# Kernel tuning notes

Hardware: AMD Instinct MI355X
Metric: run time of the kernel (lower is better)

Reference implementation:

```python
import math
import jax
import jax.numpy as jnp
from jax import lax

D_MODEL = 2048
BATCH = 2
SEQ = 8192
DEPTH = 4

N_MIXERS = 3
HEAD_DIM = 128
ROPE_THETA = 10000.0
NORM_EPS = 1e-6
D_FF = 4 * D_MODEL
BAND_BLOCK = 128

NSA_HEADS = D_MODEL // HEAD_DIM
NSA_KV_GROUPS = 4
NSA_REP = NSA_HEADS // NSA_KV_GROUPS
NSA_KV_WIDTH = NSA_KV_GROUPS * HEAD_DIM
CMP_BLOCK = 32
CMP_STRIDE = 16
CMP_HIDDEN = 4 * HEAD_DIM
SEL_BLOCK = 64
SEL_TOPK = 16
NSA_WINDOW = 512
NSA_Q_CHUNK = 64
FORCED_BONUS = 1e9
NSA_IN_WIDTH = NSA_HEADS * HEAD_DIM + 6 * NSA_KV_WIDTH + 3 * NSA_HEADS

DIL_HEADS = D_MODEL // HEAD_DIM
DIL_PATTERNS = ((128, 1), (512, 4), (2048, 16))
DIL_IN_WIDTH = len(DIL_PATTERNS) * 3 * DIL_HEADS * HEAD_DIM

D_RNN = 2688
RNN_BLOCKS = 16
RNN_BLOCK_DIM = D_RNN // RNN_BLOCKS
CONV_WIDTH = 4
LRU_C = 8.0


F32 = jnp.float32


def rmsnorm(x, gain):
    x32 = x.astype(F32)
    return x32 * lax.rsqrt(jnp.mean(x32 * x32, axis=-1, keepdims=True) + NORM_EPS) * gain.astype(F32)


def modulate(x, gain, shift, scale):
    return (rmsnorm(x, gain) * (1.0 + scale.astype(F32)) + shift.astype(F32)).astype(x.dtype)


def rope_tables(seq):
    inv_freq = ROPE_THETA ** (-jnp.arange(0, HEAD_DIM, 2, dtype=F32) / HEAD_DIM)
    ang = jnp.arange(seq, dtype=F32)[:, None] * inv_freq[None, :]
    return jnp.cos(ang), jnp.sin(ang)


def rope(t, cos, sin):
    t1, t2 = jnp.split(t, 2, axis=-1)
    return jnp.concatenate([t1 * cos - t2 * sin, t1 * sin + t2 * cos], axis=-1)


def banded_attention(q, k, v, window, block):
    q, k, v = q.astype(F32), k.astype(F32), v.astype(F32)
    N, G, R, L, dh = q.shape
    blk = min(block, L)
    nb = -(-L // blk)
    lp = nb * blk
    nw = -(-window // blk)
    q = jnp.pad(q, ((0, 0), (0, 0), (0, 0), (0, lp - L), (0, 0)))
    kv_pad = ((0, 0), (0, 0), (nw * blk, lp - L), (0, 0))
    kb = jnp.pad(k, kv_pad).reshape(N, G, nb + nw, blk, dh)
    vb = jnp.pad(v, kv_pad).reshape(N, G, nb + nw, blk, dh)
    kw = jnp.concatenate([kb[:, :, s:s + nb] for s in range(nw + 1)], axis=3)
    vw = jnp.concatenate([vb[:, :, s:s + nb] for s in range(nw + 1)], axis=3)
    qb = q.reshape(N, G, R, nb, blk, dh)
    s = jnp.einsum('ngrbqd,ngbkd->ngrbqk', qb, kw) / math.sqrt(dh)
    qpos = jnp.arange(nb)[:, None] * blk + jnp.arange(blk)[None, :]
    kpos = jnp.arange(nb)[:, None] * blk - nw * blk + jnp.arange((nw + 1) * blk)[None, :]
    diff = qpos[:, :, None] - kpos[:, None, :]
    mask = (diff >= 0) & (diff <= window) & (kpos[:, None, :] >= 0)
    s = jnp.where(mask, s, -jnp.inf)
    m = jnp.max(s, axis=-1, keepdims=True)
    p = jnp.exp(s - m)
    l = jnp.sum(p, axis=-1, keepdims=True)
    out = jnp.einsum('ngrbqk,ngbkd->ngrbqd', p, vw) / l
    lse = (m + jnp.log(l))[..., 0]
    out = out.reshape(N, G, R, lp, dh)[:, :, :, :L]
    lse = lse.reshape(N, G, R, lp)[:, :, :, :L]
    return out, lse


def nsa_mixer(h, w_in, cmp_pe, cmp_w1, cmp_w2, w_out, cos, sin):
    B, S, _ = h.shape
    G, R, dh = NSA_KV_GROUPS, NSA_REP, HEAD_DIM
    scale = 1.0 / math.sqrt(dh)
    hq = NSA_HEADS * dh
    proj = (h @ w_in).astype(F32)
    q = proj[..., :hq].reshape(B, S, G, R, dh).transpose(0, 2, 3, 1, 4)
    kv = proj[..., hq:hq + 6 * NSA_KV_WIDTH].reshape(B, S, 6, G, dh).transpose(2, 0, 3, 1, 4)
    k_cmp, v_cmp, k_sel, v_sel, k_win, v_win = kv[0], kv[1], kv[2], kv[3], kv[4], kv[5]
    gates = jax.nn.sigmoid(proj[..., hq + 6 * NSA_KV_WIDTH:]).reshape(B, S, G, R, 3)
    gates = gates.transpose(4, 0, 2, 3, 1)[..., None]
    q_rot = rope(q, cos, sin)
    k_sel = rope(k_sel, cos, sin)
    k_win = rope(k_win, cos, sin)

    ratio = CMP_BLOCK // CMP_STRIDE
    n_cmp = S // CMP_STRIDE - ratio + 1

    def compress(t, pe, w1, w2):
        pieces = t.reshape(B, G, S // CMP_STRIDE, CMP_STRIDE, dh)
        blocks = jnp.concatenate([pieces[:, :, j:j + n_cmp] for j in range(ratio)], axis=3) + pe.astype(F32)
        flat = blocks.reshape(B, G, n_cmp, CMP_BLOCK * dh)
        return jax.nn.gelu(flat @ w1.astype(F32)) @ w2.astype(F32)

    k_c = compress(k_cmp, cmp_pe[0], cmp_w1[0], cmp_w2[0])
    v_c = compress(v_cmp, cmp_pe[1], cmp_w1[1], cmp_w2[1])
    cmp_start = jnp.arange(n_cmp) * CMP_STRIDE
    cmp_end = cmp_start + CMP_BLOCK - 1

    n_sb = S // SEL_BLOCK
    n_top = min(SEL_TOPK, n_sb)
    sel_ids = jnp.arange(n_sb)
    sel_start = sel_ids * SEL_BLOCK
    overlap = ((cmp_start[:, None] < sel_start[None, :] + SEL_BLOCK)
               & (cmp_start[:, None] + CMP_BLOCK > sel_start[None, :])).astype(F32)
    k_sb = k_sel.reshape(B, G, n_sb, SEL_BLOCK, dh)
    v_sb = v_sel.reshape(B, G, n_sb, SEL_BLOCK, dh)
    gather_blocks = jax.vmap(jax.vmap(lambda blocks, ix: blocks[ix]))

    def chunk(ci):
        start = ci * NSA_Q_CHUNK
        qc = lax.dynamic_slice_in_dim(q, start, NSA_Q_CHUNK, axis=3)
        qrc = lax.dynamic_slice_in_dim(q_rot, start, NSA_Q_CHUNK, axis=3)
        t = start + jnp.arange(NSA_Q_CHUNK)
        s = jnp.einsum('bgrqd,bgnd->bgrqn', qc, k_c) * scale
        s = jnp.where(cmp_end[None, :] <= t[:, None], s, -jnp.inf)
        m = jnp.max(s, axis=-1, keepdims=True)
        m = jnp.where(jnp.isfinite(m), m, 0.0)
        p = jnp.exp(s - m)
        l = jnp.sum(p, axis=-1, keepdims=True)
        p = p / jnp.where(l > 0, l, 1.0)
        o_c = jnp.einsum('bgrqn,bgnd->bgrqd', p, v_c)
        imp = jnp.einsum('bgrqn,nj->bgqj', p, overlap)
        cur = t // SEL_BLOCK
        avail = sel_ids[None, :] <= cur[:, None]
        forced = (sel_ids[None, :] == 0) | (sel_ids[None, :] == cur[:, None]) | (sel_ids[None, :] == cur[:, None] - 1)
        score = jnp.where(avail, imp + FORCED_BONUS * forced, -jnp.inf)
        _, idx = lax.top_k(score, n_top)
        ks = gather_blocks(k_sb, idx)
        vs = gather_blocks(v_sb, idx)
        ss = jnp.einsum('bgrqd,bgqnkd->bgrqnk', qrc, ks) * scale
        kpos = idx[..., None] * SEL_BLOCK + jnp.arange(SEL_BLOCK)
        ok = kpos <= t[:, None, None]
        ss = jnp.where(ok[:, :, None], ss, -jnp.inf)
        ps = jax.nn.softmax(ss.reshape(ss.shape[:4] + (-1,)), axis=-1).reshape(ss.shape)
        o_s = jnp.einsum('bgrqnk,bgqnkd->bgrqd', ps, vs)
        return o_c, o_s

    o_cmp, o_sel = lax.map(chunk, jnp.arange(S // NSA_Q_CHUNK))
    o_cmp = jnp.moveaxis(o_cmp, 0, 3).reshape(B, G, R, S, dh)
    o_sel = jnp.moveaxis(o_sel, 0, 3).reshape(B, G, R, S, dh)
    o_win, _ = banded_attention(q_rot, k_win, v_win, NSA_WINDOW - 1, BAND_BLOCK)
    o = gates[0] * o_cmp + gates[1] * o_sel + gates[2] * o_win
    o = o.transpose(0, 3, 1, 2, 4).reshape(B, S, hq).astype(h.dtype)
    return o @ w_out


def dilated_mixer(h, w_in, w_out, cos, sin):
    B, S, _ = h.shape
    H, dh = DIL_HEADS, HEAD_DIM
    proj = (h @ w_in).astype(F32).reshape(B, S, len(DIL_PATTERNS), 3, H, dh).transpose(2, 3, 0, 4, 1, 5)
    outs, lses = [], []
    for g, (window, dil) in enumerate(DIL_PATTERNS):
        L = S // dil

        def to_residue(t):
            return t.reshape(B, H, L, dil, dh).transpose(0, 1, 3, 2, 4).reshape(B, H * dil, L, dh)

        q = to_residue(rope(proj[g, 0], cos, sin))[:, :, None]
        k = to_residue(rope(proj[g, 1], cos, sin))
        v = to_residue(proj[g, 2])
        o, lse = banded_attention(q, k, v, window // dil, BAND_BLOCK)
        outs.append(o.reshape(B, H, dil, L, dh).transpose(0, 1, 3, 2, 4).reshape(B, H, S, dh))
        lses.append(lse.reshape(B, H, dil, L).transpose(0, 1, 3, 2).reshape(B, H, S))
    wts = jax.nn.softmax(jnp.stack(lses), axis=0)[..., None]
    o = jnp.sum(wts * jnp.stack(outs), axis=0)
    o = o.transpose(0, 2, 1, 3).reshape(B, S, H * dh).astype(h.dtype)
    return o @ w_out


def rglru_mixer(h, w_in, conv_w, conv_b, w_gate, b_gate, lru_lambda, w_out):
    B, S, _ = h.shape
    proj = (h @ w_in).astype(F32)
    y = jax.nn.gelu(proj[..., :D_RNN])
    xr = proj[..., D_RNN:]
    xp = jnp.pad(xr, ((0, 0), (CONV_WIDTH - 1, 0), (0, 0)))
    x = conv_b.astype(F32) + xp[:, 0:S] * conv_w[0].astype(F32)
    for j in range(1, CONV_WIDTH):
        x = x + xp[:, j:j + S] * conv_w[j].astype(F32)
    xb = x.reshape(B, S, RNN_BLOCKS, RNN_BLOCK_DIM)
    gl = jnp.einsum('bsnc,gncd->gbsnd', xb, w_gate.astype(F32)).reshape(2, B, S, D_RNN)
    gl = gl + b_gate.astype(F32)[:, None, None, :]
    r = jax.nn.sigmoid(gl[0])
    i = jax.nn.sigmoid(gl[1])
    log_a = -LRU_C * r * jax.nn.softplus(-lru_lambda.astype(F32))
    a = jnp.exp(log_a)
    b = jnp.sqrt(-jnp.expm1(2.0 * log_a)) * (i * x)

    def combine(left, right):
        a1, b1 = left
        a2, b2 = right
        return a1 * a2, a2 * b1 + b2

    hs = lax.associative_scan(combine, (a, b), axis=1)[1]
    return (hs * y).astype(h.dtype) @ w_out


def sqrelu_mlp(h, w1, w2):
    return jnp.square(jax.nn.relu(h @ w1)) @ w2


def setup_inputs(seed: int = 0) -> dict:
    key = jax.random.key(seed)
    keys = iter(jax.random.split(key, 128))

    def normal(shape, scale):
        return jax.random.normal(next(keys), shape, F32) * scale

    D = D_MODEL
    inp = {'x': normal((BATCH, SEQ, D), 1.0), 'c': normal((BATCH, D), 1.0)}
    for li in range(DEPTH):
        p = 'l%d_' % li
        inp[p + 'w_ada'] = normal((D, 6 * D), 0.5 * D ** -0.5)
        inp[p + 'b_ada'] = normal((6 * D,), 0.02)
        inp[p + 'norm1'] = 1.0 + normal((D,), 0.02)
        kind = li % N_MIXERS
        if kind == 0:
            inp[p + 'w_in'] = normal((D, NSA_IN_WIDTH), D ** -0.5)
            inp[p + 'cmp_pe'] = normal((2, CMP_BLOCK, HEAD_DIM), 0.1)
            inp[p + 'cmp_w1'] = normal((2, CMP_BLOCK * HEAD_DIM, CMP_HIDDEN), (CMP_BLOCK * HEAD_DIM) ** -0.5)
            inp[p + 'cmp_w2'] = normal((2, CMP_HIDDEN, HEAD_DIM), CMP_HIDDEN ** -0.5)
            inp[p + 'w_out'] = normal((NSA_HEADS * HEAD_DIM, D), (NSA_HEADS * HEAD_DIM) ** -0.5)
        elif kind == 1:
            inp[p + 'w_in'] = normal((D, DIL_IN_WIDTH), D ** -0.5)
# ... rest of the reference not shown
```

## Files before the change

kernel.hip:

```cpp
#include <hip/hip_runtime.h>
#include <cstdio>
#include <cstdint>

#define GAS __attribute__((address_space(1)))
#define LAS __attribute__((address_space(3)))
typedef unsigned short bf16;
typedef float f32x4 __attribute__((ext_vector_type(4)));
typedef float f32x2 __attribute__((ext_vector_type(2)));
typedef unsigned u32x4 __attribute__((ext_vector_type(4)));
typedef unsigned u32x2 __attribute__((ext_vector_type(2)));
#define LDS_WAIT() asm volatile("s_waitcnt lgkmcnt(0)" ::: "memory")
__device__ __forceinline__ int fresh_s(int v) { asm volatile("" : "+s"(v)); return v; }
__device__ __forceinline__ int lane_id_asm() { int l; asm volatile("v_mbcnt_lo_u32_b32 %0, -1, 0\n\tv_mbcnt_hi_u32_b32 %0, -1, %0" : "=v"(l)); return l; }

namespace pg8 {
#define PG8_LAS __attribute__((address_space(3)))
typedef unsigned short bf16_t;
typedef short bf16x8 __attribute__((ext_vector_type(8)));
constexpr int BM = 256, BK = 64, HALF = 128, HTB = HALF * BK * 2, STAGE_BYTES = 8 * HTB, NXCD = 8, WGM = 8;
__host__ __device__ __forceinline__ int lds_byte(int r, int c) { const int st = (r >> 4) * 2 + (c >> 5), rr = r & 15, cc = c & 31, ob = rr * 64 + cc * 2; return st * 1024 + (ob ^ (((ob >> 9) & 1) << 5)); }
__host__ __device__ __forceinline__ void stage_rc(int b, int& R, int& C) { const int st = b / 1024, sb = b % 1024, swz = sb ^ (((sb >> 9) & 1) << 5); R = (st >> 1) * 16 + swz / 64; C = (st & 1) * 32 + (swz % 64) / 2; }
__host__ __device__ __forceinline__ int perm32(int rho) { const int n = rho >> 4, i = rho & 15; return 8 * (i >> 2) + 4 * n + (i & 3); }
struct Unit { int pm, pn; };
struct Gemm { const bf16_t* A; const bf16_t* Bt; int M, N, K; int dshA, dshB; };
// ... 406 lines not shown
    const float* xin32; const bf16* xin16; bf16* out; const float* gate;
    __device__ __forceinline__ void operator()(const f32x4 (&acc)[2][2][4][2], const pg8::Unit& u, int wr, int wc, int fr, int fq) const {
        const int row0 = u.pm * 256 + wr * 64 + fr, cl = wc * 32 + 8 * fq, b = (u.pm * 256) >> 13;
        f32x4 g0[2], g1[2];
#pragma unroll
        for (int bj = 0; bj < 2; ++bj) { const float* gp = gate + (size_t)b * 12288 + u.pn * 256 + bj * 128 + cl; g0[bj] = *(const f32x4*)gp; g1[bj] = *(const f32x4*)(gp + 4); }
#pragma unroll
        for (int ai = 0; ai < 2; ++ai) {
            f32x4 x0[4][2], x1[4][2];
#pragma unroll
            for (int m = 0; m < 4; ++m)
#pragma unroll
                for (int bj = 0; bj < 2; ++bj) { const size_t o = (size_t)(row0 + ai * 128 + m * 16) * D + u.pn * 256 + bj * 128 + cl;
                    if (xin32) { x0[m][bj] = *(const f32x4*)(xin32 + o); x1[m][bj] = *(const f32x4*)(xin32 + o + 4); }
                    else { const u32x4 w = *(const u32x4*)(xin16 + o); x0[m][bj] = (f32x4){lo_bf(w.x), hi_bf(w.x), lo_bf(w.y), hi_bf(w.y)}; x1[m][bj] = (f32x4){lo_bf(w.z), hi_bf(w.z), lo_bf(w.w), hi_bf(w.w)}; } }
#pragma unroll
            for (int m = 0; m < 4; ++m)
#pragma unroll
                for (int bj = 0; bj < 2; ++bj) store8_bf16(out + (size_t)(row0 + ai * 128 + m * 16) * D + u.pn * 256 + bj * 128 + cl, x0[m][bj] + g0[bj] * acc[ai][bj][m][0], x1[m][bj] + g1[bj] * acc[ai][bj][m][1]);
        }
    }
};
struct EpiRgGate {
    static constexpr bool PERM = true, AFTER_DRAIN = false;
    const bf16* X; const float *bgate, *LSP; unsigned* AB;
    __device__ __forceinline__ void operator()(const f32x4 (&acc)[2][2][4][2], const pg8::Unit& u, int wr, int wc, int fr, int fq) const {
        const int row0 = u.pm * 256 + wr * 64 + fr, ch0 = u.pn * 128 + wc * 32 + 8 * fq;
        u32x4 xw[2][4];
#pragma unroll
        for (int ai = 0; ai < 2; ++ai)
#pragma unroll
            for (int m = 0; m < 4; ++m) xw[ai][m] = *(const u32x4*)(X + (size_t)(row0 + ai * 128 + m * 16) * DRNN + ch0);
        const f32x4 br0 = *(const f32x4*)(bgate + ch0), br1 = *(const f32x4*)(bgate + ch0 + 4);
        const f32x4 bi0 = *(const f32x4*)(bgate + DRNN + ch0), bi1 = *(const f32x4*)(bgate + DRNN + ch0 + 4);
        const f32x4 ls0 = *(const f32x4*)(LSP + ch0), ls1 = *(const f32x4*)(LSP + ch0 + 4);
#pragma unroll
        EPI_LOOP_ROWS {
            const size_t o = (size_t)(row0 + ai * 128 + m * 16) * DRNN + ch0;
            const u32x4 xv = xw[ai][m];
            const f32x4 x0 = (f32x4){lo_bf(xv.x), hi_bf(xv.x), lo_bf(xv.y), hi_bf(xv.y)}, x1 = (f32x4){lo_bf(xv.z), hi_bf(xv.z), lo_bf(xv.w), hi_bf(xv.w)};
            const f32x4 r0 = acc[ai][0][m][0] + br0, r1 = acc[ai][0][m][1] + br1, i0 = acc[ai][1][m][0] + bi0, i1 = acc[ai][1][m][1] + bi1;
            u32x4 w0, w1;
#pragma unroll
            for (int e = 0; e < 4; ++e) {
                float la = ls0[e] * sigmoidf_(r0[e]); float bb = sqrtf(fmaxf(-expm1f(2.0f * la), 0.f)) * (sigmoidf_(i0[e]) * x0[e]); w0[e] = pk2(la * 1.4426950408889634f, bb);
                la = ls1[e] * sigmoidf_(r1[e]); bb = sqrtf(fmaxf(-expm1f(2.0f * la), 0.f)) * (sigmoidf_(i1[e]) * x1[e]); w1[e] = pk2(la * 1.4426950408889634f, bb);
            }
            *(u32x4*)(AB + o) = w0; *(u32x4*)(AB + o + 4) = w1;
        }
    }
};

__device__ __forceinline__ const float* inp(const Params& P, int i) { i = __builtin_amdgcn_readfirstlane(i); asm volatile("" : "+s"(i)); return P.in[i]; }
enum { MAP_ID = 0, MAP_NSA = 1, MAP_DIL = 2, MAP_RG = 3 };
struct Job { const float* W; int ldw, K; bf16* WT; int ldt, n_begin, n_rows, map, srcoff; };
__device__ __forceinline__ int srccol(int map, int n, int srcoff) {
    if (map == MAP_ID) return n + srcoff;
    if (map == MAP_NSA) {
        if (n < 2048) return (n & ~127) + sigma_d(n & 127);
        if (n < 3072) return n;
        if (n < 3584) return (n & ~127) + sigma_d(n & 127);
        if (n < 4096) return ((n + 512) & ~127) + sigma_d(n & 127);
        if (n < 4144) return 5120 + (n - 4096);
        if (n < 4352) return -1;
        if (n < 4864) return n - 768;
        return n - 256;
    }
    if (map == MAP_DIL) { const int j = (n >> 11) % 3; return j < 2 ? (n & ~127) + sigma_d(n & 127) : n; }
    if (n < DRNN) return n; if (n < RG_XOFF) return -1; if (n < RG_XOFF + DRNN) return n - (RG_XOFF - DRNN); return -1;
}
__device__ __forceinline__ bool is_sigma(int map, int n) {
    if (map == MAP_NSA) return n < 2048 || (n >= 3072 && n < 4096);
    if (map == MAP_DIL) return ((n >> 11) % 3) < 2;
    return false;
}
__device__ __forceinline__ void conv_item(const Job& J, int item, LAS float* scr, int lane) {
    const int nblk = J.n_rows / 32, kb = item / nblk, nb = item % nblk, k0 = 64 * kb, n0 = J.n_begin + 32 * nb, nl0 = n0 - J.n_begin;
    const int ks = lane >> 3, c4 = lane & 7;
    const bool sig = is_sigma(J.map, nl0);
    const int dl0 = sig ? 8 * (c4 & 3) + (c4 >> 2) : 4 * c4, dstep = sig ? 2 : 1;
    const int sc4 = srccol(J.map, nl0 + dl0, J.srcoff);
    f32x4 v[8];
#pragma unroll
    for (int i = 0; i < 8; ++i) v[i] = sc4 >= 0 ? *(const f32x4*)(J.W + (size_t)(k0 + 8 * i + ks) * J.ldw + sc4) : (f32x4){0.f, 0.f, 0.f, 0.f};
#pragma unroll
    for (int i = 0; i < 8; ++i) { LAS float* d = scr + (8 * i + ks) * 33 + dl0; d[0] = v[i][0]; d[dstep] = v[i][1]; d[2 * dstep] = v[i][2]; d[3 * dstep] = v[i][3]; }
    LDS_WAIT();
    const int c = lane & 7;
#pragma unroll
    for (int j = 0; j < 4; ++j) { const int n = (lane >> 3) + 8 * j; const LAS float* sp = scr + (8 * c) * 33 + n;
        u32x4 o; o.x = pk2(sp[0 * 33], sp[1 * 33]); o.y = pk2(sp[2 * 33], sp[3 * 33]); o.z = pk2(sp[4 * 33], sp[5 * 33]); o.w = pk2(sp[6 * 33], sp[7 * 33]);
        *(u32x4*)(J.WT + (size_t)(n0 + n) * J.ldt + k0 + 8 * c) = o; }
    LDS_WAIT();
}
constexpr int NJOBS = 24;
__device__ __forceinline__ Job get_job(const Params& P, int jid) {
    bf16* WB = (bf16*)(P.ws + WS_W);
    Job J; J.srcoff = 0; J.map = MAP_ID; J.n_begin = 0;
    if (jid < 12) {
        const int slot = jid / 6, r = jid % 6, bi = slot == 0 ? 2 : 34; bf16* base = WB + (size_t)slot * WE_NSA_SZ;
        if (r == 0) { J.W = inp(P, bi + 3); J.ldw = 5168; J.K = 2048; J.WT = base + WE_NSA_WIN; J.ldt = 2048; J.n_rows = NSA_N; J.map = MAP_NSA; }
        else if (r < 5) { const int kv = (r - 1) >> 1, half = (r - 1) & 1;
            J.W = inp(P, bi + 5) + (size_t)kv * 4096 * 512 + (size_t)half * 2048 * 512; J.ldw = 512; J.K = 2048;
            J.WT = base + WE_NSA_W1 + (size_t)kv * 1024 * 2048; J.ldt = 2048; J.n_begin = half * 512; J.n_rows = 512; }
        else { J.W = inp(P, bi + 7); J.ldw = 2048; J.K = 2048; J.WT = base + WE_NSA_WOUT; J.ldt = 2048; J.n_rows = 2048; }
    } else if (jid == 12) { J.W = inp(P, 13 + 3); J.ldw = DIL_N; J.K = 2048; J.WT = WB + WE_DIL; J.ldt = 2048; J.n_rows = DIL_N; J.map = MAP_DIL; }
    else if (jid == 13) { J.W = inp(P, 13 + 4); J.ldw = 2048; J.K = 2048; J.WT = WB + WE_DIL_WOUT; J.ldt = 2048; J.n_rows = 2048; }
    else if (jid == 14) { J.W = inp(P, 21 + 3); J.ldw = 2 * DRNN; J.K = 2048; J.WT = WB + WE_RG; J.ldt = 2048; J.n_rows = RG_N; J.map = MAP_RG; }
    else if (jid == 15) { J.W = inp(P, 21 + 9); J.ldw = 2048; J.K = DRNN; J.WT = WB + WE_RG_WOUT; J.ldt = DRNN; J.n_rows = 2048; }
    else { const int li = (jid - 16) >> 1, w = (jid - 16) & 1, bi = layer_base(li) + ff_off(li);
        if (w == 0) { J.W = inp(P, bi + 1); J.ldw = DFF; J.K = 2048; J.WT = WB + WE_FF + (size_t)li * 33554432; J.ldt = 2048; J.n_rows = DFF; }
        else { J.W = inp(P, bi + 2); J.ldw = 2048; J.K = DFF; J.WT = WB + WE_FF + (size_t)li * 33554432 + 16777216; J.ldt = DFF; J.n_rows = 2048; } }
    return J;
}

namespace fa {
typedef float f32x16 __attribute__((ext_vector_type(16)));
typedef short bf16x8 __attribute__((ext_vector_type(8)));
constexpr int KROW = 272, VROW = 144, KTILE = 64 * KROW, VTILE = 128 * VROW;
constexpr int KBUF0 = 0, VBUF0 = 3 * KTILE, IMP_OFF = VBUF0 + 2 * VTILE, MSK_OFF = RING_BYTES - 1024;
static_assert(IMP_OFF + 32768 <= MSK_OFF, "attention LDS map");
static_assert(MSK_OFF + 1024 <= RING_BYTES, "attention LDS map");
constexpr float C2 = ATT_SCALE * 1.4426950408889634f;
#define FA_MFMA(a, b, c) __builtin_amdgcn_mfma_f32_32x32x16_bf16(a, b, c, 0, 0, 0)
__device__ __forceinline__ float half_max(float v) { auto rr = __builtin_amdgcn_permlane32_swap(__float_as_uint(v), __float_as_uint(v), false, false); return fmaxf(__uint_as_float(rr[0]), __uint_as_float(rr[1])); }
__device__ __forceinline__ float half_sum(float v) { auto rr = __builtin_amdgcn_permlane32_swap(__float_as_uint(v), __float_as_uint(v), false, false); return __uint_as_float(rr[0]) + __uint_as_float(rr[1]); }
struct Src { const bf16* K0; long ldk; const bf16* V0; long ldv; int tsh; };
struct Stage { u32x4 k0, k1, v0, v1; };
__device__ __forceinline__ void stage_load_k(Stage& s, const Src& src, int T, int tid) {
    const int kr = tid >> 4, kc = tid & 15;
    const char* kb = (const char*)(src.K0 + (long)(64 * (T >> src.tsh)) * src.ldk); const char* kb2 = kb + 64 * src.ldk;
    unsigned ko = (unsigned)(kr * (int)src.ldk + kc * 8) * 2u; asm volatile("" : "+v"(ko));
    s.k0 = *(const u32x4*)(kb + ko); s.k1 = *(const u32x4*)(kb2 + ko);
}
__device__ __forceinline__ void stage_load_v(Stage& s, const Src& src, int T, int tid) {
    const int vr = tid >> 3, vp = tid & 7;
    const char* vb = (const char*)(src.V0 + 64 * (T >> src.tsh)); const char* vb2 = vb + 128 * src.ldv;
    unsigned vo = (unsigned)(vr * (int)src.ldv + vp * 8) * 2u; asm volatile("" : "+v"(vo));
    s.v0 = *(const u32x4*)(vb + vo); s.v1 = *(const u32x4*)(vb2 + vo);
}
__device__ __forceinline__ void stage_load(Stage& s, const Src& src, int T, int tid, bool withV) { stage_load_k(s, src, T, tid); if (withV) stage_load_v(s, src, T, tid); }
__device__ __forceinline__ void stage_write_k_at(const Stage& s, LAS unsigned char* ktile, int tid) {
    const int kr = tid >> 4, kc = tid & 15;
    LAS unsigned char* kb = ktile + kr * KROW + kc * 16;
    *(LAS u32x4*)kb = s.k0; *(LAS u32x4*)(kb + 32 * KROW) = s.k1;
}
__device__ __forceinline__ void stage_write_k(const Stage& s, LAS unsigned char* lds, int kbuf, int tid) { stage_write_k_at(s, lds + KBUF0 + kbuf * KTILE, tid); }
__device__ __forceinline__ void stage_write_v_at(const Stage& s, LAS unsigned char* vtile, int tid);
__device__ __forceinline__ void stage_write_v(const Stage& s, LAS unsigned char* lds, int vbuf, int tid) { stage_write_v_at(s, lds + VBUF0 + vbuf * VTILE, tid); }
__device__ __forceinline__ void stage_write_v_at(const Stage& s, LAS unsigned char* vtile, int tid) {
    const int vr = tid >> 3, vp = tid & 7, g16 = vp >> 1, half = vp & 1;
    LAS unsigned char* vb = vtile + vr * VROW + g16 * 32 + half * 8;
    *(LAS u32x2*)(vb) = (u32x2){s.v0.x, s.v0.y}; *(LAS u32x2*)(vb + 16) = (u32x2){s.v0.z, s.v0.w};
    *(LAS u32x2*)(vb + 64 * VROW) = (u32x2){s.v1.x, s.v1.y}; *(LAS u32x2*)(vb + 64 * VROW + 16) = (u32x2){s.v1.z, s.v1.w};
}
__device__ __forceinline__ void stage_write(const Stage& s, LAS unsigned char* lds, int buf, int tid, bool withV) { stage_write_k(s, lds, buf, tid); if (withV) stage_write_v(s, lds, buf, tid); }
__device__ __forceinline__ void load_q(bf16x8 (&qf)[8], const bf16* qrow, int hi) {
#pragma unroll
    for (int kk = 0; kk < 8; ++kk) qf[kk] = *(const bf16x8*)(qrow + kk * 16 + hi * 8);
}
#define FA_PIPE_16() do { __builtin_amdgcn_sched_group_barrier(0x100, 4, 0); \
    _Pragma("unroll") for (int i_ = 0; i_ < 12; ++i_) { __builtin_amdgcn_sched_group_barrier(0x008, 1, 0); __builtin_amdgcn_sched_group_barrier(0x100, 1, 0); } \
    __builtin_amdgcn_sched_group_barrier(0x008, 4, 0); } while (0)
__device__ __forceinline__ void qk_tile_at(f32x16& p0, f32x16& p1, const LAS unsigned char* ktile, const bf16x8 (&qf)[8], int c32, int hi);
__device__ __forceinline__ void qk_tile(f32x16& p0, f32x16& p1, const LAS unsigned char* lds, int buf, const bf16x8 (&qf)[8], int c32, int hi) { qk_tile_at(p0, p1, lds + KBUF0 + buf * KTILE, qf, c32, hi); }
__device__ __forceinline__ void qk_tile_at(f32x16& p0, f32x16& p1, const LAS unsigned char* ktile, const bf16x8 (&qf)[8], int c32, int hi) {
#pragma unroll
// ... 115 lines not shown
    Stage st; f32x16 sA, sB;
    const int n = T1 - T0 + 1; const bool lateqk = __builtin_amdgcn_readfirstlane(tid >> 8) != 0;
    __syncthreads();
    {   Stage st1;
        stage_load(st, src, T0, tid, true); if (n > 1) stage_load_k(st1, src, T0 + 1, tid);
        stage_write(st, lds, 0, tid, true); if (n > 1) stage_write_k(st1, lds, 1, tid); }
    if (n > 2) stage_load_k(st, src, T0 + 2, tid);
    if (n > 1) stage_load_v(st, src, T0 + 1, tid);
    __syncthreads();
    int lo, hi_; bool rowoff; flash_flags(mk, T0, src.tsh, lo, hi_, rowoff);
    bool act = !__all(rowoff);
    if (act) qk_half(sA, lds, 0, 0, qf, c32, hi);
#pragma unroll 1
    for (int i = 0; i < n; ++i) {
        if (i > 0) __syncthreads();
        if (i + 2 < n) stage_write_k(st, lds, (i + 2) % 3, tid);
        if (i + 1 < n) stage_write_v(st, lds, (i + 1) & 1, tid);
        if (i + 3 < n) stage_load_k(st, src, T0 + i + 3, tid);
        if (i + 2 < n) stage_load_v(st, src, T0 + i + 2, tid);
        const bool needrange = __any(!rowoff && !(lo <= 0 && hi_ >= 63));
        bf16x8 pa[2];
        if (act) { if (!lateqk) qk_half(sB, lds, i % 3, 1, qf, c32, hi);
                   softmax_half(sA, 0, needrange, lo, hi_, hi, rowoff, m, l, o, pa); pv_half(o, lds, i & 1, 0, pa, c32, hi);
                   if (lateqk) qk_half(sB, lds, i % 3, 1, qf, c32, hi); }
        int lo2 = 0, hi2 = 0; bool off2 = true, act2 = false;
        if (i + 1 < n) { flash_flags(mk, T0 + i + 1, src.tsh, lo2, hi2, off2); act2 = !__all(off2); }
        if (act2 && !lateqk) qk_half(sA, lds, (i + 1) % 3, 0, qf, c32, hi);
        if (act) { softmax_half(sB, 1, needrange, lo, hi_, hi, rowoff, m, l, o, pa); pv_half(o, lds, i & 1, 1, pa, c32, hi); }
        if (act2 && lateqk) qk_half(sA, lds, (i + 1) % 3, 0, qf, c32, hi);
        lo = lo2; hi_ = hi2; rowoff = off2; act = act2;
    }
}

constexpr int ASLOT = KTILE + VTILE;
constexpr int ANSLOT = 4;
static_assert(ANSLOT * ASLOT <= MSK_OFF, "async ring must not reach the selection masks");
__device__ __forceinline__ void lds_signal(volatile LAS unsigned* w, int lane) {
    asm volatile("s_waitcnt lgkmcnt(0)" ::: "memory");
    if (lane == 0) (void)__hip_atomic_fetch_add((LAS unsigned*)w, 1u, __ATOMIC_RELAXED, __HIP_MEMORY_SCOPE_WORKGROUP);
}
__device__ __forceinline__ void lds_wait(volatile LAS unsigned* w, unsigned target) {
    unsigned spins = 0;
    while ((unsigned)__builtin_amdgcn_readfirstlane(*w) < target) { __builtin_amdgcn_s_sleep(1); if (++spins > (1u << 22)) break; }
    asm volatile("" ::: "memory");
}
__device__ __forceinline__ void flash_pass_async(LAS unsigned char* lds, int tid, int lane, int c32, int hi, int T0, int T1, const Src& src, const Msk& mk, const bf16x8 (&qf)[8],
                                                 float& m, float& l, f32x16 (&o)[4]) {
    volatile LAS unsigned* fill = (volatile LAS unsigned*)(lds + RING_BYTES + 2048); volatile LAS unsigned* done = fill + 8;
    const int n = T1 - T0 + 1;
    Stage st;
    __syncthreads();
    if (tid < 16) fill[tid] = 0u;
    stage_load(st, src, T0, tid, true);
    __syncthreads();
    stage_write_k_at(st, lds, tid); stage_write_v_at(st, lds + KTILE, tid); lds_signal(fill + 0, lane);
    if (n > 1) stage_load(st, src, T0 + 1, tid, true);
#pragma unroll 1
    for (int i = 0; i < n; ++i) {
        const int s0 = i % ANSLOT;
        if (i + 1 < n) { const int s1 = (i + 1) % ANSLOT;
            lds_wait(done + s1, 8u * (unsigned)((i + 1) / ANSLOT));
            stage_write_k_at(st, lds + s1 * ASLOT, tid); stage_write_v_at(st, lds + s1 * ASLOT + KTILE, tid); lds_signal(fill + s1, lane);
            if (i + 2 < n) stage_load(st, src, T0 + i + 2, tid, true); }
        int lo, hi_; bool rowoff; flash_flags(mk, T0 + i, src.tsh, lo, hi_, rowoff);
        if (!__all(rowoff)) {
            lds_wait(fill + s0, 8u * (unsigned)(i / ANSLOT + 1));
            f32x16 p0, p1; bf16x8 pa[4];
            qk_tile_at(p0, p1, lds + s0 * ASLOT, qf, c32, hi);
            if (__any(!rowoff && !(lo <= 0 && hi_ >= 63))) mask_range(p0, p1, lo, hi_, hi);
            softmax_step(p0, p1, rowoff, m, l, o, pa);
            pv_tile_at(o, lds + s0 * ASLOT + KTILE, pa, c32, hi);
        }
        lds_signal(done + s0, lane);
    }
}
}

__device__ __forceinline__ void nsa_item(LAS unsigned char* lds, int wave, int lane, int b, int g, int c, const bf16* Q, const bf16* QR, const bf16* KCB, const bf16* VCT,
                                         const bf16* KS, const bf16* KW, const bf16* VT, const float* GT, float* OACC, bf16* ATT) {
    using namespace fa;
    const int tid = wave * 64 + lane, c32 = lane & 31, hi = lane >> 5;
    const int tl = wave * 8 + (c32 >> 2), head = c32 & 3, t = c * 64 + tl, mrow = b * SEQ + t, hq = g * 4 + head, bg = b * 4 + g;
    LAS float* IMP = (LAS float*)(lds + IMP_OFF); LAS unsigned* MSK = (LAS unsigned*)(lds + MSK_OFF);
    bf16x8 qf[8]; f32x16 o[4]; float m, l;
#define NSA_PTRS() int mr_ = mrow, hq_ = hq; asm volatile("" : "+v"(mr_), "+v"(hq_)); const float* gp = GT + (size_t)(mr_ * 48 + hq_ * 3); float* oacc = OACC + (size_t)mr_ * 2048 + (unsigned)(hq_ * 128); (void)gp; (void)oacc
    {
        { int mr_ = mrow, hq_ = hq; asm volatile("" : "+v"(mr_), "+v"(hq_)); load_q(qf, Q + (size_t)mr_ * 2048 + (unsigned)(hq_ * 128), hi); }
        const int NTc = (4 * c + 3 + 63) >> 6;
        const int qhi = (t - 31) >> 4;
        const Src src{KCB + (size_t)bg * 512 * 128, 128, VCT + (size_t)bg * 128 * 512, 512, 0};
        m = -1e30f; l = 0.f;
        Stage st;
        __syncthreads();
        stage_load(st, src, 0, tid, false);
#pragma unroll 1
        for (int T = 0; T < NTc; ++T) {
            const int buf = T & 1;
            stage_write(st, lds, buf, tid, false);
            __syncthreads();
            if (T + 1 < NTc) stage_load(st, src, T + 1, tid, false);
            f32x16 p0, p1;
            qk_tile(p0, p1, lds, buf, qf, c32, hi);
            mask_range(p0, p1, 0, qhi - 64 * T, hi);
            float mx = p0[0];
#pragma unroll
            for (int r = 1; r < 16; ++r) mx = fmaxf(mx, p0[r]);
#pragma unroll
            for (int r = 0; r < 16; ++r) mx = fmaxf(mx, p1[r]);
            mx = half_max(mx);
            const float mn = fmaxf(m, mx), alpha = __builtin_amdgcn_exp2f((m - mn) * C2), mnL = -mn * C2; m = mn;
            float ps = 0.f;
#pragma unroll
            for (int r = 0; r < 16; ++r) ps += __builtin_amdgcn_exp2f(fmaf(p0[r], C2, mnL)) + __builtin_amdgcn_exp2f(fmaf(p1[r], C2, mnL));
            l = l * alpha + half_sum(ps);
        }
        const float inv = l > 0.f ? 1.0f / l : 0.f, mnL = -m * C2;
#pragma unroll
        for (int db = 0; db < 4; ++db)
#pragma unroll
            for (int r = 0; r < 16; ++r) o[db][r] = 0.f;
        float carry = 0.f;
        __syncthreads();
        stage_load(st, src, 0, tid, true);
#pragma unroll 1
        for (int T = 0; T < NTc; ++T) {
            const int buf = T & 1;
            stage_write(st, lds, buf, tid, true);
            __syncthreads();
            if (T + 1 < NTc) stage_load(st, src, T + 1, tid, true);
            f32x16 p0, p1; bf16x8 pa[4];
            qk_tile(p0, p1, lds, buf, qf, c32, hi);
            mask_range(p0, p1, 0, qhi - 64 * T, hi);
#pragma unroll
            for (int r = 0; r < 16; ++r) { p0[r] = __builtin_amdgcn_exp2f(fmaf(p0[r], C2, mnL)) * inv; p1[r] = __builtin_amdgcn_exp2f(fmaf(p1[r], C2, mnL)) * inv; }
#pragma unroll
            for (int hf = 0; hf < 2; ++hf) {
                float qs[4], flo[4], fhi[4];
#pragma unroll
                for (int q4 = 0; q4 < 4; ++q4) {
                    const float e0 = hf ? p1[4 * q4] : p0[4 * q4], e1 = hf ? p1[4 * q4 + 1] : p0[4 * q4 + 1], e2 = hf ? p1[4 * q4 + 2] : p0[4 * q4 + 2], e3 = hf ? p1[4 * q4 + 3] : p0[4 * q4 + 3];
                    qs[q4] = (e0 + e1) + (e2 + e3);
                    auto rr = __builtin_amdgcn_permlane32_swap(__float_as_uint(e3), __float_as_uint(e3), false, false);
                    flo[q4] = __uint_as_float(rr[0]); fhi[q4] = __uint_as_float(rr[1]);
                }
#pragma unroll
                for (int q4 = 0; q4 < 4; ++q4) {
                    const float cin = hi ? flo[q4] : (q4 == 0 ? carry : fhi[q4 == 0 ? 0 : q4 - 1]);
                    float v = qs[q4] + cin; v += __shfl_xor(v, 1); v += __shfl_xor(v, 2);
                    if (head == 0) IMP[tl * 128 + 16 * T + 8 * hf + 2 * q4 + hi] = v;
                }
                carry = fhi[3];
            }
            pa[0] = pack8r<0>(p0); pa[1] = pack8r<8>(p0); pa[2] = pack8r<0>(p1); pa[3] = pack8r<8>(p1);
            pv_tile(o, lds, buf, pa, c32, hi);
        }
        NSA_PTRS();
        const float g0 = gp[0];
#pragma unroll
        for (int db = 0; db < 4; ++db)
#pragma unroll
            for (int q4 = 0; q4 < 4; ++q4)
                *(f32x4*)(oacc + 32 * db + 8 * q4 + 4 * hi) = (f32x4){o[db][4 * q4] * g0, o[db][4 * q4 + 1] * g0, o[db][4 * q4 + 2] * g0, o[db][4 * q4 + 3] * g0};
    }
    LDS_WAIT();
#ifndef REP_TOPK
#define REP_TOPK 1
#endif
#pragma unroll 1
    for (int rep_ = 0; rep_ < fresh_s(REP_TOPK); ++rep_)
#pragma unroll 1
    for (int tk = 0; tk < 8; ++tk) {
        LAS float* row = IMP + (wave * 8 + tk) * 128;
        const int j0 = lane, j1 = lane + 64;
        const float v0 = row[j0], v1 = row[j1];
        const float val0 = j0 > c ? -INFINITY : ((j0 == 0 || j0 == c || j0 == c - 1) ? 3.0e38f : v0);
        const float val1 = j1 > c ? -INFINITY : ((j1 == c || j1 == c - 1) ? 3.0e38f : v1);
        LDS_WAIT();
        row[j0] = val0; row[j1] = val1;
        LDS_WAIT();
        int cnt0 = 0, cnt1 = 0;
#pragma unroll 4
        for (int i4 = 0; i4 <= (c >> 2); ++i4) {
            const f32x4 x = *(const LAS f32x4*)(row + 4 * i4);
#pragma unroll
            for (int e = 0; e < 4; ++e) { const int i = 4 * i4 + e; cnt0 += (x[e] > val0 || (x[e] == val0 && i < j0)) ? 1 : 0; cnt1 += (x[e] > val1 || (x[e] == val1 && i < j1)) ? 1 : 0; } }
        const unsigned long long m0 = __ballot(j0 <= c && cnt0 < 16), m1 = __ballot(j1 <= c && cnt1 < 16);
        if (lane == 0) { LAS unsigned* mp = MSK + (wave * 8 + tk) * 4; mp[0] = (unsigned)m0; mp[1] = (unsigned)(m0 >> 32); mp[2] = (unsigned)m1; mp[3] = (unsigned)(m1 >> 32); }
    }
    LDS_WAIT();
    { int mr_ = mrow, hq_ = hq; asm volatile("" : "+v"(mr_), "+v"(hq_)); load_q(qf, QR + (size_t)mr_ * 2048 + (unsigned)(hq_ * 128), hi); }
    {
        Msk mk; mk.qlo = 0; mk.qhi = t; mk.sel = MSK + tl * 4;
        #ifdef PROBE_SEL2
        const Src src{KS + (size_t)b * SEQ * 512 + g * 128, 512, VT + (size_t)(g * 128) * LDV + (size_t)b * SEQ, LDV, 1};
#else
        const Src src{KS + (size_t)b * SEQ * 512 + g * 128, 512, VT + (size_t)(g * 128) * LDV + (size_t)b * SEQ, LDV, 0};
#endif
#ifndef REP_SEL
#define REP_SEL 1
#endif
        m = -1e30f; l = 0.f;
#pragma unroll
        for (int db = 0; db < 4; ++db)
#pragma unroll
            for (int r = 0; r < 16; ++r) o[db][r] = 0.f;
#ifdef PROBE_SEL2
        flash_pass(lds, tid, c32, hi, 0, 2 * c + 1, src, mk, qf, m, l, o);
#else
        flash_pass_async(lds, tid, lane, c32, hi, 0, c, src, mk, qf, m, l, o);
#endif
        NSA_PTRS();
        const float sc = gp[1] / l;
#pragma unroll
        for (int db = 0; db < 4; ++db)
#pragma unroll
            for (int q4 = 0; q4 < 4; ++q4) { float* p = oacc + 32 * db + 8 * q4 + 4 * hi; const f32x4 a = *(const f32x4*)p;
                *(f32x4*)p = (f32x4){a[0] + o[db][4 * q4] * sc, a[1] + o[db][4 * q4 + 1] * sc, a[2] + o[db][4 * q4 + 2] * sc, a[3] + o[db][4 * q4 + 3] * sc}; }
    }
    {
        Msk mk; mk.qlo = t - 511; mk.qhi = t; mk.sel = nullptr;
        const Src src{KW + (size_t)b * SEQ * 512 + g * 128, 512, VT + (size_t)(512 + g * 128) * LDV + (size_t)b * SEQ, LDV, 0};
        m = -1e30f; l = 0.f;
#pragma unroll
        for (int db = 0; db < 4; ++db)
#pragma unroll
            for (int r = 0; r < 16; ++r) o[db][r] = 0.f;
        flash_pass(lds, tid, c32, hi, c >= 8 ? c - 8 : 0, c, src, mk, qf, m, l, o);
        NSA_PTRS();
        const float sc = gp[2] / l;
        bf16* arow = ATT + (size_t)mr_ * 2048 + (unsigned)(hq_ * 128);
#pragma unroll
        for (int db = 0; db < 4; ++db)
#pragma unroll
            for (int q4 = 0; q4 < 4; ++q4) { const f32x4 a = *(const f32x4*)(oacc + 32 * db + 8 * q4 + 4 * hi);
                u32x2 w; w.x = pk2(a[0] + o[db][4 * q4] * sc, a[1] + o[db][4 * q4 + 1] * sc); w.y = pk2(a[2] + o[db][4 * q4 + 2] * sc, a[3] + o[db][4 * q4 + 3] * sc);
                *(u32x2*)(arow + 32 * db + 8 * q4 + 4 * hi) = w; }
    }
#undef NSA_PTRS
}

__device__ __forceinline__ void dil_item(LAS unsigned char* lds, int wave, int lane, int p, int sq, int h, int qb, const bf16* QK, const bf16* VT, float* OACC, float* ML, bf16* ATT) {
    using namespace fa;
    const int tid = wave * 64 + lane, c32 = lane & 31, hi = lane >> 5, dsh = 2 * p, L = SEQ >> dsh;
    const int b = sq >> dsh, r = sq & ((1 << dsh) - 1), q = qb * 256 + wave * 32 + c32, mrow = b * SEQ + (q << dsh) + r;
    const size_t seqbase = (size_t)sq * L;
    bf16x8 qf[8]; f32x16 o[4]; float m = -1e30f, l = 0.f;
    load_q(qf, QK + (seqbase + q) * 4096 + h * 128, hi);
    if (p > 0) {
        const float* op = OACC + (size_t)mrow * 2048 + h * 128;
#pragma unroll
        for (int db = 0; db < 4; ++db)
#pragma unroll
            for (int q4 = 0; q4 < 4; ++q4) { const f32x4 a = *(const f32x4*)(op + 32 * db + 8 * q4 + 4 * hi); o[db][4 * q4] = a[0]; o[db][4 * q4 + 1] = a[1]; o[db][4 * q4 + 2] = a[2]; o[db][4 * q4 + 3] = a[3]; }
        const f32x2 ml = *(const f32x2*)(ML + ((size_t)mrow * 16 + h) * 2); m = ml[0]; l = ml[1];
    } else {
#pragma unroll
        for (int db = 0; db < 4; ++db)
#pragma unroll
            for (int rr = 0; rr < 16; ++rr) o[db][rr] = 0.f;
    }
    Msk mk; mk.qlo = q - 128; mk.qhi = q; mk.sel = nullptr;
    const Src src{QK + seqbase * 4096 + 2048 + h * 128, 4096, VT + (size_t)(h * 128) * LDV + seqbase, LDV, 0};
    flash_pass(lds, tid, c32, hi, qb * 4 >= 2 ? qb * 4 - 2 : 0, qb * 4 + 3, src, mk, qf, m, l, o);
    int mr_ = mrow; asm volatile("" : "+v"(mr_));
    if (p < 2) {
        float* op = OACC + (size_t)mr_ * 2048 + h * 128;
#pragma unroll
        for (int db = 0; db < 4; ++db)
#pragma unroll
            for (int q4 = 0; q4 < 4; ++q4) *(f32x4*)(op + 32 * db + 8 * q4 + 4 * hi) = (f32x4){o[db][4 * q4], o[db][4 * q4 + 1], o[db][4 * q4 + 2], o[db][4 * q4 + 3]};
        if (hi == 0) *(f32x2*)(ML + ((size_t)mr_ * 16 + h) * 2) = (f32x2){m, l};
    } else {
        const float il = 1.0f / l; bf16* arow = ATT + (size_t)mr_ * 2048 + h * 128;
#pragma unroll
        for (int db = 0; db < 4; ++db)
#pragma unroll
            for (int q4 = 0; q4 < 4; ++q4) { u32x2 w; w.x = pk2(o[db][4 * q4] * il, o[db][4 * q4 + 1] * il); w.y = pk2(o[db][4 * q4 + 2] * il, o[db][4 * q4 + 3] * il);
                *(u32x2*)(arow + 32 * db + 8 * q4 + 4 * hi) = w; }
    }
}

__device__ __forceinline__ void modulate_row(const float* x32, const bf16* x16, const float* gain, const float* shift, const float* scale, bf16* orow, float* frow, int lane) {
    f32x4 v[8]; float ss = 0.f;
    if (x32) {
#pragma unroll
        for (int j = 0; j < 8; ++j) v[j] = *(const f32x4*)(x32 + 4 * lane + 256 * j);
    } else {
        u32x2 w[8];
#pragma unroll
        for (int j = 0; j < 8; ++j) w[j] = *(const u32x2*)(x16 + 4 * lane + 256 * j);
#pragma unroll
        for (int j = 0; j < 8; ++j) v[j] = (f32x4){lo_bf(w[j].x), hi_bf(w[j].x), lo_bf(w[j].y), hi_bf(w[j].y)};
    }
#pragma unroll
    for (int j = 0; j < 8; ++j) ss += (v[j][0] * v[j][0] + v[j][1] * v[j][1]) + (v[j][2] * v[j][2] + v[j][3] * v[j][3]);
    const float rinv = rsqrtf(wave_sum(ss) * (1.0f / D) + NORM_EPS);
#pragma unroll
    for (int j = 0; j < 8; ++j) {
        const int col = 4 * lane + 256 * j;
        const f32x4 gn = *(const f32x4*)(gain + col);
        f32x4 r = v[j] * rinv * gn;
        if (shift) { const f32x4 sh = *(const f32x4*)(shift + col), sc = *(const f32x4*)(scale + col); r = r * (1.0f + sc) + sh;
            u32x2 w; w.x = pk2(r[0], r[1]); w.y = pk2(r[2], r[3]); *(u32x2*)(orow + col) = w; }
        else *(f32x4*)(frow + col) = r;
    }
}

__device__ __forceinline__ unsigned char* wsp_(unsigned char* ws, size_t off) { asm volatile("" : "+s"(off)); return ws + off; }
#define FRESH_IDS() const int wave = fresh_s(wave_s), lane = lane_id_asm(), tid = wave * 64 + lane; (void)tid; \
    const int Gf_ = fresh_s(G), bx_ = fresh_s((int)blockIdx.x); const int gw = bx_ * NWAVES + wave, NGW = Gf_ * NWAVES, gtid = bx_ * NTHREADS + tid, NGT = Gf_ * NTHREADS; \
    LAS float* wl = (LAS float*)(lds + wave * 16384); (void)lane; (void)gw; (void)NGW; (void)gtid; (void)NGT; (void)wl
__global__ void __launch_bounds__(NTHREADS, 2) mega_fwd(Params P) {
    extern __shared__ __attribute__((aligned(16))) unsigned char lds_raw[];
    LAS unsigned char* lds = (LAS unsigned char*)lds_raw;
    volatile LAS unsigned* MISC = (volatile LAS unsigned*)(lds + MISC_OFF);
    const int G = gridDim.x;
    unsigned char* ws = P.ws;
    for (int u = threadIdx.x; u < (LDS_BYTES - RING_BYTES) / 4; u += NTHREADS) ((LAS unsigned*)(lds + RING_BYTES))[u] = 0u;
    __syncthreads();
    const int wave_s = __builtin_amdgcn_readfirstlane(threadIdx.x >> 6);
    XcdBarrier bar = xcd_barrier_post((unsigned*)(ws + WS_CTL) + 4096, MISC + 8); bar.wave = wave_s;
#define GRID_BAR() xcd_barrier(bar)
#define WSP(T, off) ((T*)wsp_(ws, (off)))

    {
        FRESH_IDS();
        float* MODP = WSP(float, WS_MODP); float* COS = WSP(float, WS_COS); float* SIN = WSP(float, WS_SIN); float* BPEP = WSP(float, WS_BPEP); float* LSP = WSP(float, WS_LSP);
        const float* cv = inp(P, IN_C);
        for (int task = gw; task < 4 * 48 * 8; task += NGW) {
            const int kc = task & 7, cg = (task >> 3) % 48, l = task / (8 * 48);
            const float* w = inp(P, layer_base(l)) + (size_t)cg * 256 + lane * 4;
            f32x4 a0 = {0.f, 0.f, 0.f, 0.f}, a1 = {0.f, 0.f, 0.f, 0.f};
#pragma unroll 8
            for (int k = kc * 256; k < kc * 256 + 256; ++k) {
                const float c0 = cv[k], c1 = cv[2048 + k];
                const float s0 = c0 / (1.0f + __expf(-c0)), s1 = c1 / (1.0f + __expf(-c1));
                const f32x4 wv = *(const f32x4*)(w + (size_t)k * 12288);
                a0 += s0 * wv; a1 += s1 * wv;
            }
            *(f32x4*)(MODP + ((size_t)((kc * 4 + l) * 2 + 0)) * 12288 + cg * 256 + lane * 4) = a0;
            *(f32x4*)(MODP + ((size_t)((kc * 4 + l) * 2 + 1)) * 12288 + cg * 256 + lane * 4) = a1;
        }
        for (int i = gtid; i < SEQ * 64; i += NGT) {
            const int t = i >> 6, f = i & 63;
            const double invf = exp2(-(double)f * (13.287712379549449 / 64.0));
            const double ang = (double)t * invf;
            const double n = rint(ang * 0.15915494309189535);
            const double r = (ang - n * 6.283185307179586) - n * 2.4492935982947064e-16;
            COS[i] = (float)cos(r); SIN[i] = (float)sin(r);
        }
        for (int task = gw; task < 2 * 2 * 2 * 16; task += NGW) {
            const int kc = task & 15, cg = (task >> 4) & 1, kv = (task >> 5) & 1, slot = task >> 6;
            const int bi = slot == 0 ? 2 : 34;
            const float* pe = inp(P, bi + 4) + kv * 4096; const float* w = inp(P, bi + 5) + (size_t)kv * 4096 * 512 + cg * 256 + lane * 4;
            f32x4 a = {0.f, 0.f, 0.f, 0.f};
#pragma unroll 8
            for (int k = kc * 256; k < kc * 256 + 256; ++k) a += pe[k] * *(const f32x4*)(w + (size_t)k * 512);
            *(f32x4*)(BPEP + (size_t)((kc * 2 + slot) * 2 + kv) * 512 + cg * 256 + lane * 4) = a;
        }
        { const float* lamp = inp(P, 21 + 8);
          for (int i = gtid; i < DRNN; i += NGT) { const double lam = (double)lamp[i]; LSP[i] = (float)(-8.0 * log1p(exp(-lam))); } }
    }
    GRID_BAR();
    {
        FRESH_IDS();
#pragma unroll 1
        for (int jid = 0; jid < NJOBS; ++jid) {
            const Job J = get_job(P, jid);
            const int nitems = (J.K / 64) * (J.n_rows / 32);
            for (int it = gw; it < nitems; it += NGW) conv_item(J, it, wl, lane);
        }
        {
            const float* wg = inp(P, 21 + 6); bf16* WG = WSP(bf16, WS_W) + WE_RG_WG;
            for (long i = gtid; i < (long)5376 * (DRNN / 8); i += NGT) {
                const int row = (int)(i / (DRNN / 8)), k8 = (int)(i % (DRNN / 8)) * 8;
                const int gate = (row >> 7) & 1, ch = (row >> 8) * 128 + (row & 127), nb = ch / 168, dd = ch % 168;
                float v[8];
#pragma unroll
                for (int e = 0; e < 8; ++e) { const int k = k8 + e; v[e] = (k / 168 == nb) ? wg[((size_t)(gate * 16 + nb) * 168 + (k % 168)) * 168 + dd] : 0.f; }
                u32x4 o; o.x = pk2(v[0], v[1]); o.y = pk2(v[2], v[3]); o.z = pk2(v[4], v[5]); o.w = pk2(v[6], v[7]);
                *(u32x4*)(WG + (size_t)row * DRNN + k8) = o;
            }
        }
        {   const float* MODP = WSP(float, WS_MODP); float* MOD = WSP(float, WS_MOD);
#pragma unroll 1
            for (int l = 0; l < 4; ++l) { const float* bias = inp(P, layer_base(l) + 1);
                for (int i = gtid; i < 2 * 12288; i += NGT) {
                    const int col = i % 12288, lb = l * 2 + i / 12288;
                    float a = bias[col];
#pragma unroll
                    for (int kc = 0; kc < 8; ++kc) a += MODP[(size_t)(kc * 8 + lb) * 12288 + col];
                    MOD[(size_t)lb * 12288 + col] = a;
                } }
            const float* BPEP = WSP(float, WS_BPEP); float* BPE = WSP(float, WS_BPE);
            for (int i = gtid; i < 2 * 2 * 512; i += NGT) { float a = 0.f;
#pragma unroll
                for (int kc = 0; kc < 16; ++kc) a += BPEP[(size_t)kc * 2048 + i];
                BPE[i] = a; }
        }
    }
    GRID_BAR();

#pragma unroll 1
    for (int li = 0; li < 4; ++li) {
        const int kind = li % 3, bi = layer_base(li);
        {   FRESH_IDS();
            const float* x32 = li == 0 ? inp(P, IN_X) : (const float*)nullptr; const bf16* XR = WSP(bf16, WS_XR); const float* gain = inp(P, bi + 2);
            const float* modl = WSP(float, WS_MOD) + (size_t)li * 2 * 12288; bf16* HN = WSP(bf16, WS_HN);
            for (int r = gw; r < M; r += NGW) { const int b = r >> 13;
                modulate_row(x32 ? x32 + (size_t)r * D : (const float*)nullptr, XR + (size_t)r * D, gain, modl + (size_t)b * 12288, modl + (size_t)b * 12288 + 2048, HN + (size_t)r * D, nullptr, lane); } }
        GRID_BAR();
        if (kind == 0) {
            const int slot = li == 0 ? 0 : 1;
            {   bf16* wbase = WSP(bf16, WS_W) + (size_t)slot * WE_NSA_SZ;
                pg8::Gemm g{WSP(bf16, WS_HN), wbase + WE_NSA_WIN, M, NSA_N1, D}; pg8::StaticOrder S; S.init(M, NSA_N1, fresh_s(G), fresh_s((int)blockIdx.x));
                EpiNsaIn E{WSP(bf16, NS_Q), WSP(bf16, NS_QR), WSP(bf16, NS_PK), WSP(bf16, NS_PV), WSP(bf16, NS_KS), WSP(bf16, NS_KW), WSP(float, NS_GT), WSP(float, WS_COS), WSP(float, WS_SIN)};
                pg8::gemm_phase<EpiNsaIn, pg8::StaticOrder, true, true>(lds, g, S, E, wave_s); }
            {
                bf16* wbase = WSP(bf16, WS_W) + (size_t)slot * WE_NSA_SZ;
                pg8::Gemm g{wbase + WE_NSA_WIN + (size_t)4352 * D, WSP(bf16, WS_HN), 1024, M, D}; pg8::StaticOrder S; S.init(1024, M, fresh_s(G), fresh_s((int)blockIdx.x));
// ... 200 lines not shown
```

Before: 10.03 ms.

## Keep NSA branch accumulators in registers, widen stores via permlane swap, nontemporal weight loads

The NSA mixer previously wrote the gated compressed-branch output to a global fp32 scratch buffer (OACC) and read it back after the selected and sliding branches. It now keeps that partial sum in registers as packed bf16, which removes the global round trips. Final attention stores use permlane32_swap to merge lanes into 16-byte writes instead of 8-byte ones. Weight reads in the conversion and adaLN prologues use nontemporal loads. The cost is more register pressure, plus bf16 rounding of intermediate branch sums, which loses some precision.

```diff
diff --git a/kernel.hip b/kernel.hip
--- a/kernel.hip
+++ b/kernel.hip
@@ -512,7 +512,7 @@
     const int sc4 = srccol(J.map, nl0 + dl0, J.srcoff);
     f32x4 v[8];
 #pragma unroll
-    for (int i = 0; i < 8; ++i) v[i] = sc4 >= 0 ? *(const f32x4*)(J.W + (size_t)(k0 + 8 * i + ks) * J.ldw + sc4) : (f32x4){0.f, 0.f, 0.f, 0.f};
+    for (int i = 0; i < 8; ++i) v[i] = sc4 >= 0 ? __builtin_nontemporal_load((const f32x4*)(J.W + (size_t)(k0 + 8 * i + ks) * J.ldw + sc4)) : (f32x4){0.f, 0.f, 0.f, 0.f};
 #pragma unroll
     for (int i = 0; i < 8; ++i) { LAS float* d = scr + (8 * i + ks) * 33 + dl0; d[0] = v[i][0]; d[dstep] = v[i][1]; d[2 * dstep] = v[i][2]; d[3 * dstep] = v[i][3]; }
     LDS_WAIT();
@@ -794,7 +794,7 @@
     const int tid = wave * 64 + lane, c32 = lane & 31, hi = lane >> 5;
     const int tl = wave * 8 + (c32 >> 2), head = c32 & 3, t = c * 64 + tl, mrow = b * SEQ + t, hq = g * 4 + head, bg = b * 4 + g;
     LAS float* IMP = (LAS float*)(lds + IMP_OFF); LAS unsigned* MSK = (LAS unsigned*)(lds + MSK_OFF);
-    bf16x8 qf[8]; f32x16 o[4]; float m, l;
+    bf16x8 qf[8]; f32x16 o[4]; float m, l; u32x4 pk[8];
 #define NSA_PTRS() int mr_ = mrow, hq_ = hq; asm volatile("" : "+v"(mr_), "+v"(hq_)); const float* gp = GT + (size_t)(mr_ * 48 + hq_ * 3); float* oacc = OACC + (size_t)mr_ * 2048 + (unsigned)(hq_ * 128); (void)gp; (void)oacc
     {
         { int mr_ = mrow, hq_ = hq; asm volatile("" : "+v"(mr_), "+v"(hq_)); load_q(qf, Q + (size_t)mr_ * 2048 + (unsigned)(hq_ * 128), hi); }
@@ -871,8 +871,7 @@
 #pragma unroll
         for (int db = 0; db < 4; ++db)
 #pragma unroll
-            for (int q4 = 0; q4 < 4; ++q4)
-                *(f32x4*)(oacc + 32 * db + 8 * q4 + 4 * hi) = (f32x4){o[db][4 * q4] * g0, o[db][4 * q4 + 1] * g0, o[db][4 * q4 + 2] * g0, o[db][4 * q4 + 3] * g0};
+            for (int q4 = 0; q4 < 4; ++q4) { pk[2 * db + (q4 >> 1)][2 * (q4 & 1)] = pk2(o[db][4 * q4] * g0, o[db][4 * q4 + 1] * g0); pk[2 * db + (q4 >> 1)][2 * (q4 & 1) + 1] = pk2(o[db][4 * q4 + 2] * g0, o[db][4 * q4 + 3] * g0); }
     }
     LDS_WAIT();
 #ifndef REP_TOPK
@@ -926,8 +925,9 @@
 #pragma unroll
         for (int db = 0; db < 4; ++db)
 #pragma unroll
-            for (int q4 = 0; q4 < 4; ++q4) { float* p = oacc + 32 * db + 8 * q4 + 4 * hi; const f32x4 a = *(const f32x4*)p;
-                *(f32x4*)p = (f32x4){a[0] + o[db][4 * q4] * sc, a[1] + o[db][4 * q4 + 1] * sc, a[2] + o[db][4 * q4 + 2] * sc, a[3] + o[db][4 * q4 + 3] * sc}; }
+            for (int q4 = 0; q4 < 4; ++q4) { const unsigned w0 = pk[2 * db + (q4 >> 1)][2 * (q4 & 1)], w1 = pk[2 * db + (q4 >> 1)][2 * (q4 & 1) + 1];
+                pk[2 * db + (q4 >> 1)][2 * (q4 & 1)] = pk2(lo_bf(w0) + o[db][4 * q4] * sc, hi_bf(w0) + o[db][4 * q4 + 1] * sc);
+                pk[2 * db + (q4 >> 1)][2 * (q4 & 1) + 1] = pk2(lo_bf(w1) + o[db][4 * q4 + 2] * sc, hi_bf(w1) + o[db][4 * q4 + 3] * sc); }
     }
     {
         Msk mk; mk.qlo = t - 511; mk.qhi = t; mk.sel = nullptr;
@@ -944,9 +944,14 @@
 #pragma unroll
         for (int db = 0; db < 4; ++db)
 #pragma unroll
-            for (int q4 = 0; q4 < 4; ++q4) { const f32x4 a = *(const f32x4*)(oacc + 32 * db + 8 * q4 + 4 * hi);
-                u32x2 w; w.x = pk2(a[0] + o[db][4 * q4] * sc, a[1] + o[db][4 * q4 + 1] * sc); w.y = pk2(a[2] + o[db][4 * q4 + 2] * sc, a[3] + o[db][4 * q4 + 3] * sc);
-                *(u32x2*)(arow + 32 * db + 8 * q4 + 4 * hi) = w; }
+            for (int qp = 0; qp < 2; ++qp) {
+                unsigned f[2][2];
+#pragma unroll
+                for (int e = 0; e < 2; ++e) { const int q4 = 2 * qp + e; const unsigned w0 = pk[2 * db + qp][2 * e], w1 = pk[2 * db + qp][2 * e + 1];
+                    f[e][0] = pk2(lo_bf(w0) + o[db][4 * q4] * sc, hi_bf(w0) + o[db][4 * q4 + 1] * sc); f[e][1] = pk2(lo_bf(w1) + o[db][4 * q4 + 2] * sc, hi_bf(w1) + o[db][4 * q4 + 3] * sc); }
+                auto r0 = __builtin_amdgcn_permlane32_swap(f[0][0], f[1][0], false, false); auto r1 = __builtin_amdgcn_permlane32_swap(f[0][1], f[1][1], false, false);
+                u32x4 w; w.x = r0[0]; w.y = r1[0]; w.z = r0[1]; w.w = r1[1];
+                *(u32x4*)(arow + 32 * db + 16 * qp + 8 * hi) = w; }
     }
 #undef NSA_PTRS
 }
@@ -987,8 +992,13 @@
 #pragma unroll
         for (int db = 0; db < 4; ++db)
 #pragma unroll
-            for (int q4 = 0; q4 < 4; ++q4) { u32x2 w; w.x = pk2(o[db][4 * q4] * il, o[db][4 * q4 + 1] * il); w.y = pk2(o[db][4 * q4 + 2] * il, o[db][4 * q4 + 3] * il);
-                *(u32x2*)(arow + 32 * db + 8 * q4 + 4 * hi) = w; }
+            for (int qp = 0; qp < 2; ++qp) {
+                unsigned f[2][2];
+#pragma unroll
+                for (int e = 0; e < 2; ++e) { const int q4 = 2 * qp + e; f[e][0] = pk2(o[db][4 * q4] * il, o[db][4 * q4 + 1] * il); f[e][1] = pk2(o[db][4 * q4 + 2] * il, o[db][4 * q4 + 3] * il); }
+                auto r0 = __builtin_amdgcn_permlane32_swap(f[0][0], f[1][0], false, false); auto r1 = __builtin_amdgcn_permlane32_swap(f[0][1], f[1][1], false, false);
+                u32x4 w; w.x = r0[0]; w.y = r1[0]; w.z = r0[1]; w.w = r1[1];
+                *(u32x4*)(arow + 32 * db + 16 * qp + 8 * hi) = w; }
     }
 }
 
@@ -1047,7 +1057,7 @@
             for (int k = kc * 256; k < kc * 256 + 256; ++k) {
                 const float c0 = cv[k], c1 = cv[2048 + k];
                 const float s0 = c0 / (1.0f + __expf(-c0)), s1 = c1 / (1.0f + __expf(-c1));
-                const f32x4 wv = *(const f32x4*)(w + (size_t)k * 12288);
+                const f32x4 wv = __builtin_nontemporal_load((const f32x4*)(w + (size_t)k * 12288));
                 a0 += s0 * wv; a1 += s1 * wv;
             }
             *(f32x4*)(MODP + ((size_t)((kc * 4 + l) * 2 + 0)) * 12288 + cg * 256 + lane * 4) = a0;
```

Result: faster. 9.827 ms (-2.1%).
